# Kernel optimization log

Hardware: AMD Instinct MI355X
Metric: run time of the kernel (lower is better)

Reference implementation:

```python
"""Hybrid macaron residual block with two parallel token mixers merged by per-channel sigmoid gates.

Per layer (pre-RMSNorm everywhere, plain residual adds):
  x <- x + 1/2 * SwiGLU_1(RMSNorm(x))
  h  = RMSNorm(x); one combined input projection h @ w_in whose columns are split into
       [conv GLU input | q | k | v (3 dilation head groups) | conv gate | attention gate]
       branch A: Conformer convolution module (GLU -> causal depthwise conv w=31 -> LayerNorm -> swish -> pointwise)
       branch B: causal LongNet-style dilated sliding-window attention with ALiBi,
                 head groups (window, dilation) = (128,1), (512,4), (2048,16); group outputs for the
                 same head slot merged by their softmax denominators, then projected to D_MODEL
  x <- x + W_o( sigmoid(g_A) * A + sigmoid(g_B) * B )
  x <- x + 1/2 * SwiGLU_2(RMSNorm(x))
final RMSNorm.
Input x: (BATCH, SEQ, D_MODEL) float32. Output: (BATCH, SEQ, D_MODEL).
"""
import jax, jax.numpy as jnp
from jax import lax
import numpy as np

D_MODEL = 1024
BATCH = 8
SEQ = 4096
DEPTH = 1

CONV_CH = D_MODEL
CONV_WIDTH = 31
HEAD_DIM = 128
HEADS_PER_GROUP = 4
ATTN_GROUPS = ((128, 1), (512, 4), (2048, 16))
N_GROUPS = len(ATTN_GROUPS)
N_ATTN_HEADS = HEADS_PER_GROUP * N_GROUPS
ATTN_WIDTH = N_ATTN_HEADS * HEAD_DIM
ATTN_OUT_WIDTH = HEADS_PER_GROUP * HEAD_DIM
BLOCK = 128
D_FF = 2816
EPS = 1e-6
IN_WIDTH = 2 * CONV_CH + 3 * ATTN_WIDTH + 2 * D_MODEL


def _alibi_slopes():
    h = np.arange(1, N_ATTN_HEADS + 1, dtype=np.float32)
    return np.power(np.float32(2.0), -8.0 * h / np.float32(N_ATTN_HEADS)).astype(np.float32)


def rmsnorm(x, g):
    xf = x.astype(jnp.float32)
    y = xf * lax.rsqrt(jnp.mean(xf * xf, axis=-1, keepdims=True) + EPS)
    return (y * g.astype(jnp.float32)).astype(x.dtype)


def swiglu_ffn(h, w_gate, w_up, w_down):
    return (jax.nn.silu(h @ w_gate) * (h @ w_up)) @ w_down


def conformer_conv(u, dw_kernel, dw_bias, ln_gain, ln_bias, w_out):
    a, b = jnp.split(u, 2, axis=-1)
    z = a * jax.nn.sigmoid(b)
    z = lax.conv_general_dilated(
        z, dw_kernel[:, None, :], window_strides=(1,),
        padding=[(CONV_WIDTH - 1, 0)],
        dimension_numbers=('NWC', 'WIO', 'NWC'),
        feature_group_count=CONV_CH) + dw_bias
    zf = z.astype(jnp.float32)
    mu = jnp.mean(zf, axis=-1, keepdims=True)
    var = jnp.mean(jnp.square(zf - mu), axis=-1, keepdims=True)
    zf = (zf - mu) * lax.rsqrt(var + EPS) * ln_gain.astype(jnp.float32) + ln_bias.astype(jnp.float32)
    z = jax.nn.silu(zf).astype(u.dtype)
    return z @ w_out


def dilated_group_attention(q, k, v, slopes, window, dilation):
    """Causal dilated sliding window: query t attends to t - dilation*j, j = 0..window/dilation.
    q, k, v: (B, S, H, E); slopes: (H,). Returns normalised output (B, S, H, E) and
    log softmax denominator (B, S, H) in float32."""
    B, S, H, E = q.shape
    span = window // dilation
    chunk = dilation * BLOCK
    s_pad = -(-S // chunk) * chunk
    L = s_pad // dilation
    nb = L // BLOCK

    def to_blocks(t):
        t = jnp.pad(t, ((0, 0), (0, s_pad - S), (0, 0), (0, 0)))
        t = t.reshape(B, L, dilation, H, E)
        t = t.transpose(0, 3, 2, 1, 4)
        return t.reshape(B, H, dilation, nb, BLOCK, E)

    def with_prev(t):
        prev = jnp.pad(t[:, :, :, :-1], ((0, 0), (0, 0), (0, 0), (1, 0), (0, 0), (0, 0)))
        return jnp.concatenate([prev, t], axis=4)

    qb = to_blocks(q)
    kc = with_prev(to_blocks(k))
    vc = with_prev(to_blocks(v))

    scores = jnp.einsum('bhrnqe,bhrnke->bhrnqk', qb, kc).astype(jnp.float32) * (E ** -0.5)
    qi = jnp.arange(BLOCK)[:, None]
    ki = jnp.arange(2 * BLOCK)[None, :]
    steps = BLOCK + qi - ki
    in_band = (steps >= 0) & (steps <= span)
    first_block = (jnp.arange(nb) == 0)[:, None, None]
    valid = in_band[None] & ~(first_block & (ki < BLOCK)[None])
    bias = -slopes[:, None, None] * (dilation * steps).astype(jnp.float32)
    scores = scores + bias[None, :, None, None]
    scores = jnp.where(valid[None, None, None], scores, -jnp.inf)
    m = jnp.max(scores, axis=-1, keepdims=True)
    p = jnp.exp(scores - m)
    denom = jnp.sum(p, axis=-1, keepdims=True)
    out = jnp.einsum('bhrnqk,bhrnke->bhrnqe', p.astype(vc.dtype), vc).astype(jnp.float32) / denom
    lse = (m + jnp.log(denom))[..., 0]

    out = out.astype(q.dtype).reshape(B, H, dilation, L, E).transpose(0, 3, 2, 1, 4)
    out = out.reshape(B, s_pad, H, E)[:, :S]
    lse = lse.reshape(B, H, dilation, L).transpose(0, 3, 2, 1).reshape(B, s_pad, H)[:, :S]
    return out, lse


def setup_inputs(seed: int = 0) -> dict:
    key = jax.random.key(seed)
    ks = jax.random.split(key, 24)

    def w(k, shape, fan_in):
        return jax.random.normal(k, shape, jnp.float32) * (fan_in ** -0.5)

    def gain(k, shape):
        return 1.0 + 0.02 * jax.random.normal(k, shape, jnp.float32)

    def small(k, shape):
        return 0.02 * jax.random.normal(k, shape, jnp.float32)

    Lr = DEPTH
    return {
        "x": jax.random.normal(ks[0], (BATCH, SEQ, D_MODEL), jnp.float32),
        "ffn1_norm": gain(ks[1], (Lr, D_MODEL)),
        "ffn1_w_gate": w(ks[2], (Lr, D_MODEL, D_FF), D_MODEL),
        "ffn1_w_up": w(ks[3], (Lr, D_MODEL, D_FF), D_MODEL),
        "ffn1_w_down": w(ks[4], (Lr, D_FF, D_MODEL), D_FF),
        "mix_norm": gain(ks[5], (Lr, D_MODEL)),
        "w_in": w(ks[6], (Lr, D_MODEL, IN_WIDTH), D_MODEL),
        "conv_dw_kernel": w(ks[7], (Lr, CONV_WIDTH, CONV_CH), CONV_WIDTH),
        "conv_dw_bias": small(ks[8], (Lr, CONV_CH)),
        "conv_ln_gain": gain(ks[9], (Lr, CONV_CH)),
        "conv_ln_bias": small(ks[10], (Lr, CONV_CH)),
        "conv_w_out": w(ks[11], (Lr, CONV_CH, D_MODEL), CONV_CH),
        "attn_w_out": w(ks[12], (Lr, ATTN_OUT_WIDTH, D_MODEL), ATTN_OUT_WIDTH),
        "w_o": w(ks[13], (Lr, D_MODEL, D_MODEL), D_MODEL),
        "ffn2_norm": gain(ks[14], (Lr, D_MODEL)),
        "ffn2_w_gate": w(ks[15], (Lr, D_MODEL, D_FF), D_MODEL),
        "ffn2_w_up": w(ks[16], (Lr, D_MODEL, D_FF), D_MODEL),
        "ffn2_w_down": w(ks[17], (Lr, D_FF, D_MODEL), D_FF),
        "final_norm": gain(ks[18], (D_MODEL,)),
    }


def reference(x, ffn1_norm, ffn1_w_gate, ffn1_w_up, ffn1_w_down, mix_norm, w_in,
              conv_dw_kernel, conv_dw_bias, conv_ln_gain, conv_ln_bias, conv_w_out,
              attn_w_out, w_o, ffn2_norm, ffn2_w_gate, ffn2_w_up, ffn2_w_down, final_norm):
    B, S, _ = x.shape
    slopes = jnp.asarray(_alibi_slopes())
    split_at = [2 * CONV_CH,
                2 * CONV_CH + ATTN_WIDTH,
                2 * CONV_CH + 2 * ATTN_WIDTH,
                2 * CONV_CH + 3 * ATTN_WIDTH,
                2 * CONV_CH + 3 * ATTN_WIDTH + D_MODEL]
    for l in range(DEPTH):
        x = x + 0.5 * swiglu_ffn(rmsnorm(x, ffn1_norm[l]), ffn1_w_gate[l], ffn1_w_up[l], ffn1_w_down[l])

        h = rmsnorm(x, mix_norm[l])
        proj = h @ w_in[l]
        u_conv, q, k, v, g_conv, g_attn = jnp.split(proj, split_at, axis=-1)

        y_conv = conformer_conv(u_conv, conv_dw_kernel[l], conv_dw_bias[l],
                                conv_ln_gain[l], conv_ln_bias[l], conv_w_out[l])

        q = q.reshape(B, S, N_GROUPS, HEADS_PER_GROUP, HEAD_DIM)
        k = k.reshape(B, S, N_GROUPS, HEADS_PER_GROUP, HEAD_DIM)
        v = v.reshape(B, S, N_GROUPS, HEADS_PER_GROUP, HEAD_DIM)
        outs, lses = [], []
        for gi, (window, dilation) in enumerate(ATTN_GROUPS):
            o_g, lse_g = dilated_group_attention(
                q[:, :, gi], k[:, :, gi], v[:, :, gi],
                slopes[gi * HEADS_PER_GROUP:(gi + 1) * HEADS_PER_GROUP], window, dilation)
            outs.append(o_g)
            lses.append(lse_g)
        outs = jnp.stack(outs, axis=0)
        lam = jax.nn.softmax(jnp.stack(lses, axis=0), axis=0)
        attn = jnp.sum(lam[..., None].astype(outs.dtype) * outs, axis=0)
        y_attn = attn.reshape(B, S, ATTN_OUT_WIDTH) @ attn_w_out[l]

        mixed = jax.nn.sigmoid(g_conv) * y_conv + jax.nn.sigmoid(g_attn) * y_attn
        x = x + mixed @ w_o[l]

        x = x + 0.5 * swiglu_ffn(rmsnorm(x, ffn2_norm[l]), ffn2_w_gate[l], ffn2_w_up[l], ffn2_w_down[l])
    return rmsnorm(x, final_norm)
```

## Files before the change

### kernel.hip

```cpp
#include <hip/hip_runtime.h>
#include <cstdio>
#include <cstdint>
namespace pg8 {
#define PG8_LAS __attribute__((address_space(3)))
typedef unsigned short bf16_t;
typedef short bf16x8 __attribute__((ext_vector_type(8)));
typedef float f32x4 __attribute__((ext_vector_type(4)));
typedef unsigned u32x4 __attribute__((ext_vector_type(4)));
constexpr int BM = 256, BK = 64, HALF = 128, HTB = HALF * BK * 2  , STAGE_BYTES = 8 * HTB, NXCD = 8, WGM = 8;

__host__ __device__ __forceinline__ int lds_byte(int r, int c) { const int st = (r >> 4) * 2 + (c >> 5), rr = r & 15, cc = c & 31, ob = rr * 64 + cc * 2; return st * 1024 + (ob ^ (((ob >> 9) & 1) << 5)); }
__host__ __device__ __forceinline__ void stage_rc(int b, int& R, int& C) { const int st = b / 1024, sb = b % 1024, swz = sb ^ (((sb >> 9) & 1) << 5); R = (st >> 1) * 16 + swz / 64; C = (st & 1) * 32 + (swz % 64) / 2; }
__host__ __device__ __forceinline__ int perm32(int rho) { const int n = rho >> 4, i = rho & 15; return 8 * (i >> 2) + 4 * n + (i & 3); }

struct Unit { int pm, pn; };
struct Gemm { const bf16_t* A; const bf16_t* Bt; int M, N, K; };

struct StaticOrder {
    int nM, nN, nwg, G, c;
    __host__ __device__ void init(int M, int N, int G_, int c_) { nM = M / BM; nN = N / BM; nwg = nM * nN; G = G_; c = c_; }
    __host__ __device__ bool next(int i, Unit& u) const {
        const long L = (long)i * G + c; if (L >= nwg) return false;
        int wgid = (int)L; { const int q = nwg / NXCD, r = nwg % NXCD, xcd = wgid % NXCD, off = wgid / NXCD; wgid = (xcd < r ? xcd * (q + 1) : r * (q + 1) + (xcd - r) * q) + off; }
        const int nig = WGM * nN, gid = wgid / nig, fm = gid * WGM, gsz = (nM - fm) < WGM ? (nM - fm) : WGM;
        u.pm = fm + ((wgid % nig) % gsz); u.pn = (wgid % nig) / gsz; return true;
    }
    __device__ __forceinline__ void a_ready(const Unit&) const {}
    __device__ __forceinline__ void done(const Unit&) const {}
};

typedef float f32x2_t __attribute__((ext_vector_type(2))); typedef __bf16 bf16x2_t __attribute__((ext_vector_type(2)));
__device__ __forceinline__ unsigned cvt_pk_bf16(float lo, float hi) { const f32x2_t v = {lo, hi}; const bf16x2_t b = __builtin_convertvector(v, bf16x2_t); return __builtin_bit_cast(unsigned, b); }
typedef float f32x2 __attribute__((ext_vector_type(2)));
__device__ __forceinline__ float sigmoid_f(float x) { return __builtin_amdgcn_rcpf(1.0f + __builtin_amdgcn_exp2f(-1.4426950408889634f * x)); }
__device__ __forceinline__ float bf_lo(unsigned u) { return __uint_as_float(u << 16); }
__device__ __forceinline__ float bf_hi(unsigned u) { return __uint_as_float(u & 0xffff0000u); }

template <int ACT> struct EpiPair {
    static constexpr bool PERM = true, AFTER_DRAIN = false;
    bf16_t* O; int ldo;
    __device__ __forceinline__ void operator()(const f32x4 (&acc)[2][2][4][2], const Unit& u, int wr, int wc, int fr, int fq) const {
        const int row0 = u.pm * BM + wr * 64 + fr, col0 = u.pn * HALF + wc * 32 + 8 * fq;
#pragma unroll
        for (int ai = 0; ai < 2; ++ai)
#pragma unroll
            for (int m = 0; m < 4; ++m) {
                float v[8];
#pragma unroll
                for (int n = 0; n < 2; ++n)
#pragma unroll
                    for (int i = 0; i < 4; ++i) { const float a = acc[ai][0][m][n][i], b = acc[ai][1][m][n][i];
                        v[n * 4 + i] = (ACT == 0) ? a * sigmoid_f(a) * b : a * sigmoid_f(b); }
                u32x4 w; w.x = cvt_pk_bf16(v[0], v[1]); w.y = cvt_pk_bf16(v[2], v[3]); w.z = cvt_pk_bf16(v[4], v[5]); w.w = cvt_pk_bf16(v[6], v[7]);
                *(u32x4*)(O + (size_t)(row0 + ai * HALF + m * 16) * ldo + col0) = w; }
    }
};
template <bool BASE_BF16> struct EpiResid {
    static constexpr bool PERM = true, AFTER_DRAIN = false;
    const void* base; bf16_t* outb; float alpha;
    __device__ __forceinline__ void operator()(const f32x4 (&acc)[2][2][4][2], const Unit& u, int wr, int wc, int fr, int fq) const {
        const int row0 = u.pm * BM + wr * 64 + fr, col0 = u.pn * BM + wc * 32 + 8 * fq;
#pragma unroll
        for (int ai = 0; ai < 2; ++ai)
#pragma unroll
            for (int m = 0; m < 4; ++m) { const size_t off = (size_t)(row0 + ai * HALF + m * 16) * 1024 + col0;
#pragma unroll
                for (int bj = 0; bj < 2; ++bj) { f32x4 b0, b1;
                    if (BASE_BF16) { const u32x4 r = *(const u32x4*)((const bf16_t*)base + off + bj * HALF);
                        b0 = (f32x4){bf_lo(r.x), bf_hi(r.x), bf_lo(r.y), bf_hi(r.y)}; b1 = (f32x4){bf_lo(r.z), bf_hi(r.z), bf_lo(r.w), bf_hi(r.w)}; }
                    else { b0 = *(const f32x4*)((const float*)base + off + bj * HALF); b1 = *(const f32x4*)((const float*)base + off + bj * HALF + 4); }
                    const f32x4 v0 = b0 + acc[ai][bj][m][0] * alpha, v1 = b1 + acc[ai][bj][m][1] * alpha;
                    u32x4 w; w.x = cvt_pk_bf16(v0[0], v0[1]); w.y = cvt_pk_bf16(v0[2], v0[3]); w.z = cvt_pk_bf16(v1[0], v1[1]); w.w = cvt_pk_bf16(v1[2], v1[3]);
                    *(u32x4*)(outb + off + bj * HALF) = w; } }
    }
};
struct EpiQKV {
    static constexpr bool PERM = true, AFTER_DRAIN = false;
    bf16_t* O; size_t tstride; float qscale;
    __device__ __forceinline__ void operator()(const f32x4 (&acc)[2][2][4][2], const Unit& u, int wr, int wc, int fr, int fq) const {
        const int row0 = u.pm * BM + wr * 64 + fr; const int t = u.pn / 6, ct = u.pn - 6 * t, dsh = 2 * (ct >> 1);
        bf16_t* base = O + (size_t)t * tstride + wc * 32 + 8 * fq; const float sc = (t == 0) ? qscale : 1.0f;
#pragma unroll
        for (int ai = 0; ai < 2; ++ai)
#pragma unroll
            for (int m = 0; m < 4; ++m) { const int row = row0 + ai * HALF + m * 16, b = row >> 12, s = row & 4095;
                const int pos = ((s & ((1 << dsh) - 1)) << (12 - dsh)) + (s >> dsh);
#pragma unroll
                for (int bj = 0; bj < 2; ++bj) { const f32x4 v0 = acc[ai][bj][m][0] * sc, v1 = acc[ai][bj][m][1] * sc;
                    u32x4 w; w.x = cvt_pk_bf16(v0[0], v0[1]); w.y = cvt_pk_bf16(v0[2], v0[3]); w.z = cvt_pk_bf16(v1[0], v1[1]); w.w = cvt_pk_bf16(v1[2], v1[3]);
                    *(u32x4*)(base + ((size_t)((b * 12 + 2 * ct + bj) * 4096 + pos)) * 128) = w; } }
    }
};
struct EpiSig {
    static constexpr bool PERM = true, AFTER_DRAIN = false;
    bf16_t* O; int ldo;
    __device__ __forceinline__ void operator()(const f32x4 (&acc)[2][2][4][2], const Unit& u, int wr, int wc, int fr, int fq) const {
        const int row0 = u.pm * BM + wr * 64 + fr, col0 = u.pn * BM + wc * 32 + 8 * fq;
#pragma unroll
        for (int ai = 0; ai < 2; ++ai)
#pragma unroll
            for (int m = 0; m < 4; ++m) { bf16_t* rowp = O + (size_t)(row0 + ai * HALF + m * 16) * ldo + col0;
#pragma unroll
                for (int bj = 0; bj < 2; ++bj) { float v[8];
#pragma unroll
                    for (int n = 0; n < 2; ++n)
#pragma unroll
                        for (int i = 0; i < 4; ++i) v[n * 4 + i] = sigmoid_f(acc[ai][bj][m][n][i]);
                    u32x4 w; w.x = cvt_pk_bf16(v[0], v[1]); w.y = cvt_pk_bf16(v[2], v[3]); w.z = cvt_pk_bf16(v[4], v[5]); w.w = cvt_pk_bf16(v[6], v[7]);
                    *(u32x4*)(rowp + bj * HALF) = w; } }
    }
};
template <bool HAS_BASE> struct EpiGate {
    static constexpr bool PERM = true, AFTER_DRAIN = false;
    const bf16_t* base; const bf16_t* gate; int ldg; bf16_t* O;
    __device__ __forceinline__ void operator()(const f32x4 (&acc)[2][2][4][2], const Unit& u, int wr, int wc, int fr, int fq) const {
        const int row0 = u.pm * BM + wr * 64 + fr, col0 = u.pn * BM + wc * 32 + 8 * fq;
#pragma unroll
        for (int ai = 0; ai < 2; ++ai)
#pragma unroll
            for (int m = 0; m < 4; ++m) { const size_t r = (size_t)(row0 + ai * HALF + m * 16);
#pragma unroll
                for (int bj = 0; bj < 2; ++bj) {
                    const u32x4 gv = *(const u32x4*)(gate + r * ldg + col0 + bj * HALF);
                    u32x4 bv = (u32x4){0u, 0u, 0u, 0u}; if (HAS_BASE) bv = *(const u32x4*)(base + r * 1024 + col0 + bj * HALF);
                    const f32x4 a0 = acc[ai][bj][m][0], a1 = acc[ai][bj][m][1];
                    float v[8];
                    v[0] = bf_lo(bv.x) + bf_lo(gv.x) * a0[0]; v[1] = bf_hi(bv.x) + bf_hi(gv.x) * a0[1];
                    v[2] = bf_lo(bv.y) + bf_lo(gv.y) * a0[2]; v[3] = bf_hi(bv.y) + bf_hi(gv.y) * a0[3];
                    v[4] = bf_lo(bv.z) + bf_lo(gv.z) * a1[0]; v[5] = bf_hi(bv.z) + bf_hi(gv.z) * a1[1];
                    v[6] = bf_lo(bv.w) + bf_lo(gv.w) * a1[2]; v[7] = bf_hi(bv.w) + bf_hi(gv.w) * a1[3];
                    u32x4 w; w.x = cvt_pk_bf16(v[0], v[1]); w.y = cvt_pk_bf16(v[2], v[3]); w.z = cvt_pk_bf16(v[4], v[5]); w.w = cvt_pk_bf16(v[6], v[7]);
                    *(u32x4*)(O + r * 1024 + col0 + bj * HALF) = w; } }
    }
};

template <class Epi, class Sched, bool ALIGN_EPI = false, bool SP2 = false>
__device__ __forceinline__ void gemm_phase(PG8_LAS unsigned char* lds, const Gemm g, const Sched& S, const Epi& E) {
    const int tid = threadIdx.x, wid = __builtin_amdgcn_readfirstlane(tid >> 6), lane = tid & 63, wr = wid >> 2, wc = wid & 3, fr = lane & 15, fq = lane >> 4;
// ... 64 lines not shown
            PG8_WAIT_V(8); PG8_WAIT_L(0); PG8_BAR; PG8_MMA(0, 0, At, B0); PG8_MMA(0, 1, At, B1); PG8_BAR; PG8_SCHED;
            PG8_LDA(At, 1, 1); PG8_STAGE(PG8_SB(1, 0), b3, voffB); PG8_STAGE(PG8_SB(1, 1), b3 + hstep, voffB); PG8_STAGE(PG8_SA(1, 0), a3, voffA);
            PG8_WAIT_V(8); PG8_WAIT_L(0); PG8_BAR; PG8_MMA(1, 0, At, B0); PG8_MMA(1, 1, At, B1); PG8_BAR; PG8_SCHED;
            } else {
            PG8_LDB(B0, 0, 0); PG8_SCHED; PG8_LDA(At, 0, 0); PG8_STAGE(PG8_SA(1, 1), a1 + hstep, voffA);
            PG8_WAIT_L(8); PG8_BAR; PG8_WAIT_L(0); PG8_MMA(0, 0, At, B0); PG8_BAR; PG8_SCHED;
            PG8_LDB(B1, 0, 1); PG8_STAGE(PG8_SB(0, 0), b2, voffB);
            PG8_BAR; PG8_WAIT_L(0); PG8_MMA(0, 1, At, B1); PG8_BAR;
            PG8_LDA(At, 0, 1); PG8_STAGE(PG8_SA(0, 0), a2, voffA);
            PG8_BAR; PG8_WAIT_L(0); PG8_MMA(1, 0, At, B0); PG8_BAR; PG8_SCHED;
            PG8_STAGE(PG8_SB(0, 1), b2 + hstep, voffB);
            PG8_WAIT_V(6); PG8_BAR; PG8_MMA(1, 1, At, B1); PG8_BAR;
            PG8_LDB(B0, 1, 0); PG8_SCHED; PG8_LDA(At, 1, 0); PG8_STAGE(PG8_SA(0, 1), a2 + hstep, voffA);
            PG8_WAIT_L(8); PG8_BAR; PG8_WAIT_L(0); PG8_MMA(0, 0, At, B0); PG8_BAR; PG8_SCHED;
            PG8_LDB(B1, 1, 1); PG8_STAGE(PG8_SB(1, 0), b3, voffB);
            PG8_BAR; PG8_WAIT_L(0); PG8_MMA(0, 1, At, B1); PG8_BAR;
            PG8_LDA(At, 1, 1); PG8_STAGE(PG8_SA(1, 0), a3, voffA);
            PG8_BAR; PG8_WAIT_L(0); PG8_MMA(1, 0, At, B0); PG8_BAR; PG8_SCHED;
            PG8_STAGE(PG8_SB(1, 1), b3 + hstep, voffB);
            PG8_WAIT_V(6); PG8_BAR; PG8_MMA(1, 1, At, B1); PG8_BAR;
            }
        }
        if constexpr (ALIGN_EPI) { if (wr == 0) PG8_BAR; }
        if constexpr (!Epi::AFTER_DRAIN) { E(acc, cur, wr, wc, fr, fq); S.done(cur); }
        if (!has_next) break;
#pragma unroll
        for (int a = 0; a < 2; ++a)
#pragma unroll
            for (int b = 0; b < 2; ++b)
#pragma unroll
                for (int m = 0; m < 4; ++m)
#pragma unroll
                    for (int n = 0; n < 2; ++n) acc[a][b][m][n] = (f32x4){0.f, 0.f, 0.f, 0.f};
        cur = nxt; cA = nA; cB = nB; ++ui;
        if constexpr (ALIGN_EPI) { if (wr == 1) PG8_BAR; }
    }
    PG8_WAIT_V(0);
    if constexpr (!ALIGN_EPI) { if (wr == 0) PG8_BAR; }
    PG8_BAR;
    if constexpr (Epi::AFTER_DRAIN) { E.fused(acc, cur, wr, wc, fr, fq, lds, wid, lane); S.done(cur); }
#undef PG8_SA
#undef PG8_SB
#undef PG8_STAGE
#undef PG8_LDA
#undef PG8_LDB
#undef PG8_MMA
#undef PG8_WAIT_V
#undef PG8_WAIT_L
#undef PG8_BAR
#undef PG8_SCHED
}
}

#include <hip/hip_cooperative_groups.h>
namespace cg = cooperative_groups;
using pg8::sigmoid_f; using pg8::bf_lo; using pg8::bf_hi;
#define LAS __attribute__((address_space(3)))
typedef unsigned short bf16;
typedef unsigned v4u __attribute__((ext_vector_type(4)));
typedef unsigned v2u __attribute__((ext_vector_type(2)));
typedef float f32x4 __attribute__((ext_vector_type(4)));
typedef float f32x2 __attribute__((ext_vector_type(2)));
typedef short bf16x8 __attribute__((ext_vector_type(8)));
typedef short v4i16_t __attribute__((ext_vector_type(4)));

constexpr int NWAVES = 8, NTHREADS = 512;
constexpr int SEQ = 4096, BATCH = 8, M = BATCH * SEQ, D = 1024, FF = 2816, NIN = 8704, AW = 1536, CW = 31;
constexpr float EPS = 1e-6f;
constexpr size_t MiB = 1u << 20;
constexpr size_t WS_CTL = 0;
constexpr size_t WS_WGU1 = 1 * MiB, WS_WD1 = 12 * MiB, WS_WGU2 = 18 * MiB, WS_WD2 = 29 * MiB, WS_WIN = 35 * MiB, WS_WC = 52 * MiB, WS_WA = 54 * MiB, WS_WO = 55 * MiB;
constexpr size_t WS_H = 58 * MiB;
constexpr size_t WS_ZC = 122 * MiB;
constexpr size_t WS_Q = 186 * MiB;
constexpr size_t WS_K = 282 * MiB;
constexpr size_t WS_V = 378 * MiB;
constexpr size_t WS_LSE = 474 * MiB;
constexpr size_t WS_ATT = 476 * MiB;
constexpr size_t WS_ZG = WS_K;
constexpr size_t WS_G = WS_K;
constexpr size_t WS_T1 = WS_K + 128 * MiB;
constexpr size_t WS_MIX = WS_H;
constexpr size_t WS_A1 = WS_Q;
constexpr size_t WS_END = 508 * MiB;
static_assert(WS_T1 + 64 * MiB <= WS_LSE && WS_A1 + (size_t)M * FF * 2 <= WS_LSE, "ws map");

constexpr int LDS_BYTES = 147456;

__device__ __forceinline__ float wave_sum(float v) {
#pragma unroll
    for (int o = 1; o < 64; o <<= 1) v += __shfl_xor(v, o);
    return v;
}
__device__ __forceinline__ unsigned pk2(float lo, float hi) { return pg8::cvt_pk_bf16(lo, hi); }

__device__ __forceinline__ int dst_row(int map, int n) {
    if (map == 3) { if (n < 1024) map = 1; else if (n < 2048) { map = 2; n -= 1024; } else map = 0; }
    if (map == 0) return n;
    return 256 * (n >> 7) + (n & 127) + (map == 2 ? 128 : 0);
}
__device__ __forceinline__ void transpose_item(const float* W, int K, int N, bf16* WT, int map, LAS float* scr, int item, int lane) {
    const int nblk = N / 32, kb = item / nblk, nb = item % nblk, k0 = 64 * kb, n0 = 32 * nb;
    float wv[32];
#pragma unroll
    for (int i = 0; i < 32; ++i) wv[i] = W[(size_t)(k0 + 2 * i + (lane >> 5)) * N + n0 + (lane & 31)];
#pragma unroll
    for (int i = 0; i < 32; ++i) scr[(2 * i + (lane >> 5)) * 33 + (lane & 31)] = wv[i];
    asm volatile("s_waitcnt lgkmcnt(0)" ::: "memory");
    const int c = lane & 7; const int r0 = dst_row(map, n0);
#pragma unroll
    for (int j = 0; j < 4; ++j) { const int n = (lane >> 3) + 8 * j; const LAS float* s = scr + (8 * c) * 33 + n;
        v4u o; o.x = pk2(s[0 * 33], s[1 * 33]); o.y = pk2(s[2 * 33], s[3 * 33]); o.z = pk2(s[4 * 33], s[5 * 33]); o.w = pk2(s[6 * 33], s[7 * 33]);
        *(v4u*)(WT + (size_t)(r0 + n) * K + k0 + 8 * c) = o; }
    asm volatile("s_waitcnt lgkmcnt(0)" ::: "memory");
}

template <bool OUT_BF16> __device__ __forceinline__ void rms_rows(const float* X, const float* gain, void* out, int gw, int NGW, int lane) {
    f32x4 gv[4];
#pragma unroll
    for (int j = 0; j < 4; ++j) gv[j] = ((const f32x4*)gain)[lane + 64 * j];
    for (int m0 = gw * 4; m0 < M; m0 += NGW * 4) {
        f32x4 v[4][4]; float s[4];
#pragma unroll
        for (int r = 0; r < 4; ++r) { const f32x4* xr = (const f32x4*)(X + (size_t)(m0 + r) * D) + lane;
#pragma unroll
            for (int j = 0; j < 4; ++j) v[r][j] = xr[64 * j]; }
#pragma unroll
        for (int r = 0; r < 4; ++r) { float a = 0.f;
#pragma unroll
            for (int j = 0; j < 4; ++j) a += (v[r][j].x * v[r][j].x + v[r][j].y * v[r][j].y) + (v[r][j].z * v[r][j].z + v[r][j].w * v[r][j].w);
// ... 44 lines not shown
    f32x4 gv[4];
#pragma unroll
    for (int j = 0; j < 4; ++j) gv[j] = ((const f32x4*)gain)[lane + 64 * j];
    for (int m0 = gw * 4; m0 < M; m0 += NGW * 4) {
        v2u raw[4][4]; f32x4 v[4][4]; float s[4];
#pragma unroll
        for (int r = 0; r < 4; ++r) { const v2u* xr = (const v2u*)(Xb + (size_t)(m0 + r) * D) + lane;
#pragma unroll
            for (int j = 0; j < 4; ++j) raw[r][j] = xr[64 * j]; }
#pragma unroll
        for (int r = 0; r < 4; ++r) { float a = 0.f;
#pragma unroll
            for (int j = 0; j < 4; ++j) { v[r][j] = (f32x4){bf_lo(raw[r][j].x), bf_hi(raw[r][j].x), bf_lo(raw[r][j].y), bf_hi(raw[r][j].y)};
                a += (v[r][j].x * v[r][j].x + v[r][j].y * v[r][j].y) + (v[r][j].z * v[r][j].z + v[r][j].w * v[r][j].w); }
            s[r] = a; }
#pragma unroll
        for (int o = 1; o < 64; o <<= 1) {
#pragma unroll
            for (int r = 0; r < 4; ++r) s[r] += __shfl_xor(s[r], o); }
#pragma unroll
        for (int r = 0; r < 4; ++r) { const float rstd = 1.0f / sqrtf(s[r] * (1.0f / D) + EPS); f32x4* o = (f32x4*)(out + (size_t)(m0 + r) * D) + lane;
#pragma unroll
            for (int j = 0; j < 4; ++j) o[64 * j] = v[r][j] * rstd * gv[j]; }
    }
}

constexpr int CT = 16;
__device__ __forceinline__ void conv_phase(const bf16* Zg, const float* dwk, const float* dwb, const float* lng, const float* lnb, bf16* ZC, LAS float* red, int vcu, int G) {
    const int tid = threadIdx.x, lane = tid & 63, wave = tid >> 6, c = 2 * tid;
    float w0[CW], w1[CW];
#pragma unroll
    for (int j = 0; j < CW; ++j) { const f32x2 t = *(const f32x2*)(dwk + j * D + c); w0[j] = t.x; w1[j] = t.y; }
    const f32x2 bb = *(const f32x2*)(dwb + c), gg = *(const f32x2*)(lng + c), lb = *(const f32x2*)(lnb + c);
    constexpr int NT = M / CT; const int tpb = (NT + G - 1) / G; const int tb = vcu * tpb; int te = tb + tpb; if (te > NT) te = NT;
    if (tb >= te) return;
    float z0[CT + CW - 1], z1[CT + CW - 1]; unsigned nx[CT];
    { const int t0 = tb * CT, s0 = t0 & (SEQ - 1);
#pragma unroll
        for (int i = 0; i < CT + CW - 1; ++i) { const bool valid = (s0 + i - (CW - 1)) >= 0; unsigned pk = 0u;
            if (valid) pk = *(const unsigned*)(Zg + (size_t)(t0 + i - (CW - 1)) * D + c);
            z0[i] = bf_lo(pk); z1[i] = bf_hi(pk); } }
    for (int tile = tb; tile < te; ++tile) {
        const int t0 = tile * CT; const bool more = (tile + 1 < te);
        if (more) {
#pragma unroll
            for (int i = 0; i < CT; ++i) nx[i] = *(const unsigned*)(Zg + (size_t)(t0 + CT + i) * D + c); }
// ... 219 lines not shown
        unsigned nloc = b.st[0], nx = b.st[1];
        if (nloc == 0u) { xcd_barrier_complete(bar, b.x, nloc, nx); b.st[0] = nloc; b.st[1] = nx; }
        const unsigned old = xb_add(&bar[XB_XSUB(b.x)], 1u);
        const unsigned gen = old / nloc;
        if (old + 1u == (gen + 1u) * nloc) {
            __builtin_amdgcn_fence(__ATOMIC_RELEASE, "agent");
            asm volatile("s_waitcnt vmcnt(0)" ::: "memory");
            const unsigned og = xb_add(&bar[XB_TOP], 1u);
            const unsigned tg = og / nx;
            if (og + 1u == (tg + 1u) * nx) xb_add(&bar[XB_TOPGEN], 1u);
            else XB_SPIN(xb_ld(&bar[XB_TOPGEN]) == tg, bar);
            __builtin_amdgcn_fence(__ATOMIC_ACQUIRE, "agent");
            xb_add(&bar[XB_XGEN(b.x)], 1u);
            asm volatile("s_waitcnt vmcnt(0)" ::: "memory");
        } else {
            XB_SPIN(xb_ld(&bar[XB_XGEN(b.x)]) == gen, bar);
            __builtin_amdgcn_fence(__ATOMIC_ACQUIRE, "agent");
            asm volatile("s_waitcnt vmcnt(0)" ::: "memory");
        }
    }
    __syncthreads();
}

struct Args { const float* in[19]; float* out; unsigned char* ws; int ph_lo, ph_hi; };
#ifndef MK_MULTI
#define MK_MULTI 0
#endif
#if MK_MULTI
#define GRID_SYNC() do { } while (0)
#else
#ifndef MK_CG
#define MK_CG 0
#endif
#if MK_CG
#define GRID_SYNC() do { __threadfence(); cg::this_grid().sync(); } while (0)
#else
#define GRID_SYNC() xcd_barrier(xbar)
#endif
#endif

__global__ void __launch_bounds__(NTHREADS, 2) fwd_kernel(Args args) {
    extern __shared__ __attribute__((aligned(16))) unsigned char lds_raw[];
    LAS unsigned char* lds = (LAS unsigned char*)lds_raw;
    const int tid = threadIdx.x, lane = tid & 63, wave = __builtin_amdgcn_readfirstlane(tid >> 6);
    const int G = gridDim.x, bx = blockIdx.x; const int vcu = (G % 8 == 0) ? (bx % 8) * (G / 8) + bx / 8 : bx;
    const int gw = vcu * NWAVES + wave, NGW = G * NWAVES;
    unsigned char* ws = args.ws;
#if !MK_MULTI && !MK_CG
    volatile LAS unsigned* xst = (volatile LAS unsigned*)(lds + LDS_BYTES - 128);
    if (tid < 2) xst[tid] = 0u;
    __syncthreads();
    XcdBarrier xbar = xcd_barrier_post((unsigned*)(ws + WS_CTL), xst);
#endif
    const float* x = args.in[0];
    float* X = args.out; bf16* XB = (bf16*)args.out;
    bf16* Wgu1 = (bf16*)(ws + WS_WGU1); bf16* Wd1 = (bf16*)(ws + WS_WD1); bf16* Wgu2 = (bf16*)(ws + WS_WGU2); bf16* Wd2 = (bf16*)(ws + WS_WD2);
    bf16* Win = (bf16*)(ws + WS_WIN); bf16* Wc = (bf16*)(ws + WS_WC); bf16* Wa = (bf16*)(ws + WS_WA); bf16* Wo = (bf16*)(ws + WS_WO);
    bf16* H = (bf16*)(ws + WS_H); bf16* ZC = (bf16*)(ws + WS_ZC); bf16* Qb = (bf16*)(ws + WS_Q); bf16* Kb = (bf16*)(ws + WS_K); bf16* Vb = (bf16*)(ws + WS_V);
    float* LSE = (float*)(ws + WS_LSE); bf16* ATT = (bf16*)(ws + WS_ATT); bf16* ZG = (bf16*)(ws + WS_ZG); bf16* GT = (bf16*)(ws + WS_G);
    bf16* T1 = (bf16*)(ws + WS_T1); bf16* MIX = (bf16*)(ws + WS_MIX); bf16* A1 = (bf16*)(ws + WS_A1);
    const int lo = args.ph_lo, hi = args.ph_hi;
#define IN(k) (lo <= (k) && (k) < hi)
#define SEAM(k) do { if (IN(k) && IN((k) + 1)) GRID_SYNC(); } while (0)
#define GEMM_PHASE(EPI, Aptr, Bptr, Nn, Kk, ...) do { pg8::Gemm g_{Aptr, Bptr, M, Nn, Kk}; pg8::StaticOrder S_; S_.init(M, Nn, G, bx); EPI E_{__VA_ARGS__}; \
        pg8::gemm_phase<EPI, pg8::StaticOrder, true, true>(lds, g_, S_, E_); } while (0)

    if (IN(0)) {
        LAS float* scr = (LAS float*)(lds + wave * 16384);
        constexpr int I_GU = 16 * 88, I_DN = 44 * 32, I_IN = 16 * 272, I_C = 16 * 32, I_A = 8 * 32;
        constexpr int NITEMS = 6 * I_GU + I_IN + 2 * I_C + I_A;
        static_assert(I_DN == I_GU, "items");
        for (int it = gw; it < NITEMS; it += NGW) {
            int r = it;
            if (r < I_GU) { transpose_item(args.in[2], D, FF, Wgu1, 1, scr, r, lane); continue; } r -= I_GU;
            if (r < I_GU) { transpose_item(args.in[3], D, FF, Wgu1, 2, scr, r, lane); continue; } r -= I_GU;
            if (r < I_GU) { transpose_item(args.in[4], FF, D, Wd1, 0, scr, r, lane); continue; } r -= I_GU;
            if (r < I_GU) { transpose_item(args.in[15], D, FF, Wgu2, 1, scr, r, lane); continue; } r -= I_GU;
            if (r < I_GU) { transpose_item(args.in[16], D, FF, Wgu2, 2, scr, r, lane); continue; } r -= I_GU;
            if (r < I_GU) { transpose_item(args.in[17], FF, D, Wd2, 0, scr, r, lane); continue; } r -= I_GU;
            if (r < I_IN) { transpose_item(args.in[6], D, NIN, Win, 3, scr, r, lane); continue; } r -= I_IN;
            if (r < I_C) { transpose_item(args.in[11], D, D, Wc, 0, scr, r, lane); continue; } r -= I_C;
            if (r < I_A) { transpose_item(args.in[12], 512, D, Wa, 0, scr, r, lane); continue; } r -= I_A;
            transpose_item(args.in[13], D, D, Wo, 0, scr, r, lane);
        }
        rms_rows<true>(x, args.in[1], H, gw, NGW, lane);
        __syncthreads();
    }
    SEAM(0);
    if (IN(1)) GEMM_PHASE(pg8::EpiPair<0>, H, Wgu1, 2 * FF, D, A1, FF);
    SEAM(1);
    if (IN(2)) GEMM_PHASE(pg8::EpiResid<false>, A1, Wd1, D, FF, x, XB, 0.5f);
    SEAM(2);
    if (IN(3)) rms_rows_bb(XB, args.in[5], H, gw, NGW, lane);
    SEAM(3);
    if (IN(4)) GEMM_PHASE(pg8::EpiPair<1>, H, Win, 2048, D, ZG, D);
    SEAM(4);
    if (IN(5)) conv_phase(ZG, args.in[7], args.in[8], args.in[9], args.in[10], ZC, (LAS float*)lds, vcu, G);
    SEAM(5);
    if (IN(6)) GEMM_PHASE(pg8::EpiQKV, H, Win + (size_t)2048 * D, 3 * AW, D, Qb, (size_t)(WS_K - WS_Q) / 2, 0.08838834764831845f * 1.4426950408889634f);
    SEAM(6);
    if (IN(7)) attn_phase(lds, Qb, Kb, Vb, Qb, LSE, vcu, G);
    SEAM(7);
    if (IN(8)) { merge_rows(Qb, LSE, ATT, gw, NGW, lane); __syncthreads(); }
    if (IN(8)) GEMM_PHASE(pg8::EpiSig, H, Win + (size_t)6656 * D, 2048, D, GT, 2048);
    SEAM(8);
    if (IN(9)) GEMM_PHASE(pg8::EpiGate<false>, ZC, Wc, D, D, nullptr, GT, 2048, T1);
    if (IN(10)) GEMM_PHASE(pg8::EpiGate<true>, ATT, Wa, D, 512, T1, GT + 1024, 2048, MIX);
    SEAM(10);
    if (IN(11)) GEMM_PHASE(pg8::EpiResid<true>, MIX, Wo, D, D, XB, XB, 1.0f);
    SEAM(11);
    if (IN(12)) rms_rows_bb(XB, args.in[14], H, gw, NGW, lane);
    SEAM(12);
    if (IN(13)) GEMM_PHASE(pg8::EpiPair<0>, H, Wgu2, 2 * FF, D, A1, FF);
    SEAM(13);
    if (IN(14)) GEMM_PHASE(pg8::EpiResid<true>, A1, Wd2, D, FF, XB, H, 0.5f);
    SEAM(14);
    if (IN(15)) rms_rows_b(H, args.in[18], X, gw, NGW, lane);
#undef IN
#undef SEAM
}
constexpr int NPHASES = 16;

extern "C" void kernel_launch(void* const* d_in, const int* in_sizes, int n_in, void* d_out, int out_size, void* d_ws, size_t ws_size, hipStream_t stream) {
    static int grid = 0;
    if (grid == 0) {
        if (n_in != 19 || out_size != M * D || ws_size < WS_END) { fprintf(stderr, "kernel_launch: unexpected shapes (n_in %d out %d ws %zu)\n", n_in, out_size, ws_size); grid = -1; return; }
        int dev = 0, cus = 0, per_cu = 0;
        hipGetDevice(&dev); hipDeviceGetAttribute(&cus, hipDeviceAttributeMultiprocessorCount, dev);
        if (hipFuncSetAttribute((const void*)fwd_kernel, hipFuncAttributeMaxDynamicSharedMemorySize, LDS_BYTES) != hipSuccess) { fprintf(stderr, "kernel_launch: hipFuncSetAttribute failed\n"); grid = -1; return; }
        if (hipOccupancyMaxActiveBlocksPerMultiprocessor(&per_cu, (const void*)fwd_kernel, NTHREADS, LDS_BYTES) != hipSuccess || per_cu < 1) { fprintf(stderr, "kernel_launch: occupancy query says %d\n", per_cu); per_cu = 1; }
        (void)hipGetLastError();
        if (per_cu > 1) per_cu = 1;
        grid = cus * per_cu;
    }
    if (grid < 0) return;
    Args a{};
    for (int i = 0; i < 19; ++i) a.in[i] = (const float*)d_in[i];
    a.out = (float*)d_out; a.ws = (unsigned char*)d_ws;
#if MK_MULTI
    for (int p = 0; p < NPHASES; ++p) { a.ph_lo = p; a.ph_hi = p + 1; hipLaunchKernelGGL(fwd_kernel, dim3(grid), dim3(NTHREADS), LDS_BYTES, stream, a); }
#else
    a.ph_lo = 0; a.ph_hi = NPHASES;
#if MK_CG
    void* kargs[] = {&a};
// ... 9 lines not shown
```

Baseline: 1.974 ms.

## Fold RMSNorm gains into weights and row scales into GEMM epilogues

```diff
diff --git a/kernel.hip b/kernel.hip
--- a/kernel.hip
+++ b/kernel.hip
@@ -39,17 +39,18 @@
 template <int ACT> struct EpiPair {
     static constexpr bool PERM = true, AFTER_DRAIN = false;
     bf16_t* O; int ldo;
-    __device__ __forceinline__ void operator()(const f32x4 (&acc)[2][2][4][2], const Unit& u, int wr, int wc, int fr, int fq) const {
+    __device__ __forceinline__ void operator()(const f32x4 (&acc)[2][2][4][2], const Unit& u, int wr, int wc, int fr, int fq, int ui, PG8_LAS unsigned char* lds) const {
+        const PG8_LAS float* rs = (const PG8_LAS float*)(lds + 131072);
         const int row0 = u.pm * BM + wr * 64 + fr, col0 = u.pn * HALF + wc * 32 + 8 * fq;
 #pragma unroll
         for (int ai = 0; ai < 2; ++ai)
 #pragma unroll
-            for (int m = 0; m < 4; ++m) {
+            for (int m = 0; m < 4; ++m) { const float rsv = rs[ui * 256 + ai * HALF + wr * 64 + m * 16 + fr];
                 float v[8];
 #pragma unroll
                 for (int n = 0; n < 2; ++n)
 #pragma unroll
-                    for (int i = 0; i < 4; ++i) { const float a = acc[ai][0][m][n][i], b = acc[ai][1][m][n][i];
+                    for (int i = 0; i < 4; ++i) { const float a = acc[ai][0][m][n][i] * rsv, b = acc[ai][1][m][n][i] * rsv;
                         v[n * 4 + i] = (ACT == 0) ? a * sigmoid_f(a) * b : a * sigmoid_f(b); }
                 u32x4 w; w.x = cvt_pk_bf16(v[0], v[1]); w.y = cvt_pk_bf16(v[2], v[3]); w.z = cvt_pk_bf16(v[4], v[5]); w.w = cvt_pk_bf16(v[6], v[7]);
                 *(u32x4*)(O + (size_t)(row0 + ai * HALF + m * 16) * ldo + col0) = w; }
@@ -57,13 +58,13 @@
 };
 template <bool BASE_BF16> struct EpiResid {
     static constexpr bool PERM = true, AFTER_DRAIN = false;
-    const void* base; bf16_t* outb; float alpha;
-    __device__ __forceinline__ void operator()(const f32x4 (&acc)[2][2][4][2], const Unit& u, int wr, int wc, int fr, int fq) const {
+    const void* base; bf16_t* outb; float* ss; float alpha;
+    __device__ __forceinline__ void operator()(const f32x4 (&acc)[2][2][4][2], const Unit& u, int wr, int wc, int fr, int fq, int, PG8_LAS unsigned char*) const {
         const int row0 = u.pm * BM + wr * 64 + fr, col0 = u.pn * BM + wc * 32 + 8 * fq;
 #pragma unroll
         for (int ai = 0; ai < 2; ++ai)
 #pragma unroll
-            for (int m = 0; m < 4; ++m) { const size_t off = (size_t)(row0 + ai * HALF + m * 16) * 1024 + col0;
+            for (int m = 0; m < 4; ++m) { const size_t off = (size_t)(row0 + ai * HALF + m * 16) * 1024 + col0; float sq = 0.f;
 #pragma unroll
                 for (int bj = 0; bj < 2; ++bj) { f32x4 b0, b1;
                     if (BASE_BF16) { const u32x4 r = *(const u32x4*)((const bf16_t*)base + off + bj * HALF);
@@ -71,20 +72,25 @@
                     else { b0 = *(const f32x4*)((const float*)base + off + bj * HALF); b1 = *(const f32x4*)((const float*)base + off + bj * HALF + 4); }
                     const f32x4 v0 = b0 + acc[ai][bj][m][0] * alpha, v1 = b1 + acc[ai][bj][m][1] * alpha;
                     u32x4 w; w.x = cvt_pk_bf16(v0[0], v0[1]); w.y = cvt_pk_bf16(v0[2], v0[3]); w.z = cvt_pk_bf16(v1[0], v1[1]); w.w = cvt_pk_bf16(v1[2], v1[3]);
-                    *(u32x4*)(outb + off + bj * HALF) = w; } }
+                    *(u32x4*)(outb + off + bj * HALF) = w;
+                    { const float r0 = bf_lo(w.x), r1 = bf_hi(w.x), r2 = bf_lo(w.y), r3 = bf_hi(w.y), r4 = bf_lo(w.z), r5 = bf_hi(w.z), r6 = bf_lo(w.w), r7 = bf_hi(w.w);
+                      sq += ((r0 * r0 + r1 * r1) + (r2 * r2 + r3 * r3)) + ((r4 * r4 + r5 * r5) + (r6 * r6 + r7 * r7)); } }
+                if (ss) { sq += __shfl_xor(sq, 16); sq += __shfl_xor(sq, 32); if (fq == 0) ss[(size_t)(row0 + ai * HALF + m * 16) * 16 + u.pn * 4 + wc] = sq; } }
     }
 };
 struct EpiQKV {
     static constexpr bool PERM = true, AFTER_DRAIN = false;
     bf16_t* O; size_t tstride; float qscale;
-    __device__ __forceinline__ void operator()(const f32x4 (&acc)[2][2][4][2], const Unit& u, int wr, int wc, int fr, int fq) const {
+    __device__ __forceinline__ void operator()(const f32x4 (&acc)[2][2][4][2], const Unit& u, int wr, int wc, int fr, int fq, int ui, PG8_LAS unsigned char* lds) const {
+        const PG8_LAS float* rs = (const PG8_LAS float*)(lds + 131072);
         const int row0 = u.pm * BM + wr * 64 + fr; const int t = u.pn / 6, ct = u.pn - 6 * t, dsh = 2 * (ct >> 1);
-        bf16_t* base = O + (size_t)t * tstride + wc * 32 + 8 * fq; const float sc = (t == 0) ? qscale : 1.0f;
+        bf16_t* base = O + (size_t)t * tstride + wc * 32 + 8 * fq; const float sc0 = (t == 0) ? qscale : 1.0f;
 #pragma unroll
         for (int ai = 0; ai < 2; ++ai)
 #pragma unroll
             for (int m = 0; m < 4; ++m) { const int row = row0 + ai * HALF + m * 16, b = row >> 12, s = row & 4095;
                 const int pos = ((s & ((1 << dsh) - 1)) << (12 - dsh)) + (s >> dsh);
+                const float sc = sc0 * rs[ui * 256 + ai * HALF + wr * 64 + m * 16 + fr];
 #pragma unroll
                 for (int bj = 0; bj < 2; ++bj) { const f32x4 v0 = acc[ai][bj][m][0] * sc, v1 = acc[ai][bj][m][1] * sc;
                     u32x4 w; w.x = cvt_pk_bf16(v0[0], v0[1]); w.y = cvt_pk_bf16(v0[2], v0[3]); w.z = cvt_pk_bf16(v1[0], v1[1]); w.w = cvt_pk_bf16(v1[2], v1[3]);
@@ -94,18 +100,19 @@
 struct EpiSig {
     static constexpr bool PERM = true, AFTER_DRAIN = false;
     bf16_t* O; int ldo;
-    __device__ __forceinline__ void operator()(const f32x4 (&acc)[2][2][4][2], const Unit& u, int wr, int wc, int fr, int fq) const {
+    __device__ __forceinline__ void operator()(const f32x4 (&acc)[2][2][4][2], const Unit& u, int wr, int wc, int fr, int fq, int ui, PG8_LAS unsigned char* lds) const {
+        const PG8_LAS float* rs = (const PG8_LAS float*)(lds + 131072);
         const int row0 = u.pm * BM + wr * 64 + fr, col0 = u.pn * BM + wc * 32 + 8 * fq;
 #pragma unroll
         for (int ai = 0; ai < 2; ++ai)
 #pragma unroll
-            for (int m = 0; m < 4; ++m) { bf16_t* rowp = O + (size_t)(row0 + ai * HALF + m * 16) * ldo + col0;
+            for (int m = 0; m < 4; ++m) { bf16_t* rowp = O + (size_t)(row0 + ai * HALF + m * 16) * ldo + col0; const float rsv = rs[ui * 256 + ai * HALF + wr * 64 + m * 16 + fr];
 #pragma unroll
                 for (int bj = 0; bj < 2; ++bj) { float v[8];
 #pragma unroll
                     for (int n = 0; n < 2; ++n)
 #pragma unroll
-                        for (int i = 0; i < 4; ++i) v[n * 4 + i] = sigmoid_f(acc[ai][bj][m][n][i]);
+                        for (int i = 0; i < 4; ++i) v[n * 4 + i] = sigmoid_f(acc[ai][bj][m][n][i] * rsv);
                     u32x4 w; w.x = cvt_pk_bf16(v[0], v[1]); w.y = cvt_pk_bf16(v[2], v[3]); w.z = cvt_pk_bf16(v[4], v[5]); w.w = cvt_pk_bf16(v[6], v[7]);
                     *(u32x4*)(rowp + bj * HALF) = w; } }
     }
@@ -113,7 +120,7 @@
 template <bool HAS_BASE> struct EpiGate {
     static constexpr bool PERM = true, AFTER_DRAIN = false;
     const bf16_t* base; const bf16_t* gate; int ldg; bf16_t* O;
-    __device__ __forceinline__ void operator()(const f32x4 (&acc)[2][2][4][2], const Unit& u, int wr, int wc, int fr, int fq) const {
+    __device__ __forceinline__ void operator()(const f32x4 (&acc)[2][2][4][2], const Unit& u, int wr, int wc, int fr, int fq, int, PG8_LAS unsigned char*) const {
         const int row0 = u.pm * BM + wr * 64 + fr, col0 = u.pn * BM + wc * 32 + 8 * fq;
 #pragma unroll
         for (int ai = 0; ai < 2; ++ai)
@@ -224,7 +231,7 @@
             }
         }
         if constexpr (ALIGN_EPI) { if (wr == 0) PG8_BAR; }
-        if constexpr (!Epi::AFTER_DRAIN) { E(acc, cur, wr, wc, fr, fq); S.done(cur); }
+        if constexpr (!Epi::AFTER_DRAIN) { E(acc, cur, wr, wc, fr, fq, ui, lds); S.done(cur); }
         if (!has_next) break;
 #pragma unroll
         for (int a = 0; a < 2; ++a)
@@ -271,6 +278,7 @@
 constexpr float EPS = 1e-6f;
 constexpr size_t MiB = 1u << 20;
 constexpr size_t WS_CTL = 0;
+constexpr size_t WS_SS = 256 * 1024;
 constexpr size_t WS_WGU1 = 1 * MiB, WS_WD1 = 12 * MiB, WS_WGU2 = 18 * MiB, WS_WD2 = 29 * MiB, WS_WIN = 35 * MiB, WS_WC = 52 * MiB, WS_WA = 54 * MiB, WS_WO = 55 * MiB;
 constexpr size_t WS_H = 58 * MiB;
 constexpr size_t WS_ZC = 122 * MiB;
@@ -284,7 +292,8 @@
 constexpr size_t WS_T1 = WS_K + 128 * MiB;
 constexpr size_t WS_MIX = WS_H;
 constexpr size_t WS_A1 = WS_Q;
-constexpr size_t WS_END = 508 * MiB;
+constexpr size_t WS_SSP = 508 * MiB;
+constexpr size_t WS_END = 512 * MiB;
 static_assert(WS_T1 + 64 * MiB <= WS_LSE && WS_A1 + (size_t)M * FF * 2 <= WS_LSE, "ws map");
 
 constexpr int LDS_BYTES = 147456;
@@ -301,13 +310,13 @@
     if (map == 0) return n;
     return 256 * (n >> 7) + (n & 127) + (map == 2 ? 128 : 0);
 }
-__device__ __forceinline__ void transpose_item(const float* W, int K, int N, bf16* WT, int map, LAS float* scr, int item, int lane) {
+__device__ __forceinline__ void transpose_item(const float* W, int K, int N, bf16* WT, int map, LAS float* scr, int item, int lane, const float* gain = nullptr) {
     const int nblk = N / 32, kb = item / nblk, nb = item % nblk, k0 = 64 * kb, n0 = 32 * nb;
     float wv[32];
 #pragma unroll
     for (int i = 0; i < 32; ++i) wv[i] = W[(size_t)(k0 + 2 * i + (lane >> 5)) * N + n0 + (lane & 31)];
 #pragma unroll
-    for (int i = 0; i < 32; ++i) scr[(2 * i + (lane >> 5)) * 33 + (lane & 31)] = wv[i];
+    for (int i = 0; i < 32; ++i) scr[(2 * i + (lane >> 5)) * 33 + (lane & 31)] = wv[i] * (gain ? gain[k0 + 2 * i + (lane >> 5)] : 1.0f);
     asm volatile("s_waitcnt lgkmcnt(0)" ::: "memory");
     const int c = lane & 7; const int r0 = dst_row(map, n0);
 #pragma unroll
@@ -398,6 +407,30 @@
         for (int r = 0; r < 4; ++r) { const float rstd = 1.0f / sqrtf(s[r] * (1.0f / D) + EPS); f32x4* o = (f32x4*)(out + (size_t)(m0 + r) * D) + lane;
 #pragma unroll
             for (int j = 0; j < 4; ++j) o[64 * j] = v[r][j] * rstd * gv[j]; }
+    }
+}
+
+__device__ __forceinline__ void raw_rows(const float* X, bf16* out, float* ss, int gw, int NGW, int lane) {
+    for (int m0 = gw * 4; m0 < M; m0 += NGW * 4) {
+        f32x4 v[4][4]; float s[4];
+#pragma unroll
+        for (int r = 0; r < 4; ++r) { const f32x4* xr = (const f32x4*)(X + (size_t)(m0 + r) * D) + lane;
+#pragma unroll
+            for (int j = 0; j < 4; ++j) v[r][j] = xr[64 * j]; }
+#pragma unroll
+        for (int r = 0; r < 4; ++r) { float a = 0.f;
+#pragma unroll
+            for (int j = 0; j < 4; ++j) a += (v[r][j].x * v[r][j].x + v[r][j].y * v[r][j].y) + (v[r][j].z * v[r][j].z + v[r][j].w * v[r][j].w);
+            s[r] = a; }
+#pragma unroll
+        for (int o = 1; o < 64; o <<= 1) {
+#pragma unroll
+            for (int r = 0; r < 4; ++r) s[r] += __shfl_xor(s[r], o); }
+#pragma unroll
+        for (int r = 0; r < 4; ++r) { if (lane == 0) ss[m0 + r] = s[r];
+            v2u* o8 = (v2u*)(out + (size_t)(m0 + r) * D) + lane;
+#pragma unroll
+            for (int j = 0; j < 4; ++j) { v2u w; w.x = pk2(v[r][j].x, v[r][j].y); w.y = pk2(v[r][j].z, v[r][j].w); o8[64 * j] = w; } }
     }
 }
 
@@ -663,6 +696,23 @@
     __syncthreads();
 }
 
+template <int NP> __device__ __forceinline__ void fill_rstab(LAS unsigned char* lds, const float* ssp, int N, int G, int bx, int tid) {
+    LAS float* rstab = (LAS float*)(lds + 131072); LAS int* pmtab = (LAS int*)(lds + 131072 + 12288);
+    pg8::StaticOrder S0; S0.init(M, N, G, bx); pg8::Unit u0; int nu = 0;
+    for (; nu < 12 && S0.next(nu, u0); ++nu) if (tid == 0) pmtab[nu] = u0.pm;
+    __syncthreads();
+    float sv[6];
+#pragma unroll
+    for (int k = 0; k < 6; ++k) { const int ri = tid + 512 * k; sv[k] = 0.f;
+        if (ri < nu * 256) { const float* p = ssp + (size_t)(pmtab[ri >> 8] * 256 + (ri & 255)) * NP;
+            if (NP == 16) { const f32x4 a = *(const f32x4*)p, b = *(const f32x4*)(p + 4), c = *(const f32x4*)(p + 8), d = *(const f32x4*)(p + 12);
+                sv[k] = (((a.x + a.y) + (a.z + a.w)) + ((b.x + b.y) + (b.z + b.w))) + (((c.x + c.y) + (c.z + c.w)) + ((d.x + d.y) + (d.z + d.w))); }
+            else sv[k] = p[0]; } }
+#pragma unroll
+    for (int k = 0; k < 6; ++k) { const int ri = tid + 512 * k; if (ri < nu * 256) rstab[ri] = __builtin_amdgcn_rsqf(sv[k] * (1.0f / 1024.0f) + EPS); }
+    __syncthreads();
+}
+
 struct Args { const float* in[19]; float* out; unsigned char* ws; int ph_lo, ph_hi; };
 #ifndef MK_MULTI
 #define MK_MULTI 0
@@ -695,16 +745,35 @@
 #endif
     const float* x = args.in[0];
     float* X = args.out; bf16* XB = (bf16*)args.out;
-    bf16* Wgu1 = (bf16*)(ws + WS_WGU1); bf16* Wd1 = (bf16*)(ws + WS_WD1); bf16* Wgu2 = (bf16*)(ws + WS_WGU2); bf16* Wd2 = (bf16*)(ws + WS_WD2);
-    bf16* Win = (bf16*)(ws + WS_WIN); bf16* Wc = (bf16*)(ws + WS_WC); bf16* Wa = (bf16*)(ws + WS_WA); bf16* Wo = (bf16*)(ws + WS_WO);
-    bf16* H = (bf16*)(ws + WS_H); bf16* ZC = (bf16*)(ws + WS_ZC); bf16* Qb = (bf16*)(ws + WS_Q); bf16* Kb = (bf16*)(ws + WS_K); bf16* Vb = (bf16*)(ws + WS_V);
-    float* LSE = (float*)(ws + WS_LSE); bf16* ATT = (bf16*)(ws + WS_ATT); bf16* ZG = (bf16*)(ws + WS_ZG); bf16* GT = (bf16*)(ws + WS_G);
-    bf16* T1 = (bf16*)(ws + WS_T1); bf16* MIX = (bf16*)(ws + WS_MIX); bf16* A1 = (bf16*)(ws + WS_A1);
+#define Wgu1 ((bf16*)(ws + WS_WGU1))
+#define Wd1 ((bf16*)(ws + WS_WD1))
+#define Wgu2 ((bf16*)(ws + WS_WGU2))
+#define Wd2 ((bf16*)(ws + WS_WD2))
+#define Win ((bf16*)(ws + WS_WIN))
+#define Wc ((bf16*)(ws + WS_WC))
+#define Wa ((bf16*)(ws + WS_WA))
+#define Wo ((bf16*)(ws + WS_WO))
+#define H ((bf16*)(ws + WS_H))
+#define ZC ((bf16*)(ws + WS_ZC))
+#define Qb ((bf16*)(ws + WS_Q))
+#define Kb ((bf16*)(ws + WS_K))
+#define Vb ((bf16*)(ws + WS_V))
+#define LSE ((float*)(ws + WS_LSE))
+#define ATT ((bf16*)(ws + WS_ATT))
+#define ZG ((bf16*)(ws + WS_ZG))
+#define GT ((bf16*)(ws + WS_G))
+#define T1 ((bf16*)(ws + WS_T1))
+#define MIX ((bf16*)(ws + WS_MIX))
+#define A1 ((bf16*)(ws + WS_A1))
+#define SS1 ((float*)(ws + WS_SS))
+#define SS2 ((float*)(ws + WS_SSP))
+#define SS3 ((float*)(ws + WS_SSP) + (size_t)M * 16)
     const int lo = args.ph_lo, hi = args.ph_hi;
 #define IN(k) (lo <= (k) && (k) < hi)
 #define SEAM(k) do { if (IN(k) && IN((k) + 1)) GRID_SYNC(); } while (0)
 #define GEMM_PHASE(EPI, Aptr, Bptr, Nn, Kk, ...) do { pg8::Gemm g_{Aptr, Bptr, M, Nn, Kk}; pg8::StaticOrder S_; S_.init(M, Nn, G, bx); EPI E_{__VA_ARGS__}; \
         pg8::gemm_phase<EPI, pg8::StaticOrder, true, true>(lds, g_, S_, E_); } while (0)
+#define GEMM_PHASE_RS(SSp, NP, EPI, Aptr, Bptr, Nn, Kk, ...) do { fill_rstab<NP>(lds, SSp, Nn, G, bx, tid); GEMM_PHASE(EPI, Aptr, Bptr, Nn, Kk, __VA_ARGS__); } while (0)
 
     if (IN(0)) {
         LAS float* scr = (LAS float*)(lds + wave * 16384);
@@ -713,54 +782,73 @@
         static_assert(I_DN == I_GU, "items");
         for (int it = gw; it < NITEMS; it += NGW) {
             int r = it;
-            if (r < I_GU) { transpose_item(args.in[2], D, FF, Wgu1, 1, scr, r, lane); continue; } r -= I_GU;
-            if (r < I_GU) { transpose_item(args.in[3], D, FF, Wgu1, 2, scr, r, lane); continue; } r -= I_GU;
+            if (r < I_GU) { transpose_item(args.in[2], D, FF, Wgu1, 1, scr, r, lane, args.in[1]); continue; } r -= I_GU;
+            if (r < I_GU) { transpose_item(args.in[3], D, FF, Wgu1, 2, scr, r, lane, args.in[1]); continue; } r -= I_GU;
             if (r < I_GU) { transpose_item(args.in[4], FF, D, Wd1, 0, scr, r, lane); continue; } r -= I_GU;
-            if (r < I_GU) { transpose_item(args.in[15], D, FF, Wgu2, 1, scr, r, lane); continue; } r -= I_GU;
-            if (r < I_GU) { transpose_item(args.in[16], D, FF, Wgu2, 2, scr, r, lane); continue; } r -= I_GU;
+            if (r < I_GU) { transpose_item(args.in[15], D, FF, Wgu2, 1, scr, r, lane, args.in[14]); continue; } r -= I_GU;
+            if (r < I_GU) { transpose_item(args.in[16], D, FF, Wgu2, 2, scr, r, lane, args.in[14]); continue; } r -= I_GU;
             if (r < I_GU) { transpose_item(args.in[17], FF, D, Wd2, 0, scr, r, lane); continue; } r -= I_GU;
-            if (r < I_IN) { transpose_item(args.in[6], D, NIN, Win, 3, scr, r, lane); continue; } r -= I_IN;
+            if (r < I_IN) { transpose_item(args.in[6], D, NIN, Win, 3, scr, r, lane, args.in[5]); continue; } r -= I_IN;
             if (r < I_C) { transpose_item(args.in[11], D, D, Wc, 0, scr, r, lane); continue; } r -= I_C;
             if (r < I_A) { transpose_item(args.in[12], 512, D, Wa, 0, scr, r, lane); continue; } r -= I_A;
             transpose_item(args.in[13], D, D, Wo, 0, scr, r, lane);
         }
-        rms_rows<true>(x, args.in[1], H, gw, NGW, lane);
+        raw_rows(x, H, SS1, gw, NGW, lane);
         __syncthreads();
     }
     SEAM(0);
-    if (IN(1)) GEMM_PHASE(pg8::EpiPair<0>, H, Wgu1, 2 * FF, D, A1, FF);
+    if (IN(1)) GEMM_PHASE_RS(SS1, 1, pg8::EpiPair<0>, H, Wgu1, 2 * FF, D, A1, FF);
     SEAM(1);
-    if (IN(2)) GEMM_PHASE(pg8::EpiResid<false>, A1, Wd1, D, FF, x, XB, 0.5f);
+    if (IN(2)) GEMM_PHASE(pg8::EpiResid<false>, A1, Wd1, D, FF, x, XB, SS2, 0.5f);
     SEAM(2);
-    if (IN(3)) rms_rows_bb(XB, args.in[5], H, gw, NGW, lane);
+    if (IN(3)) GEMM_PHASE_RS(SS2, 16, pg8::EpiPair<1>, XB, Win, 2048, D, ZG, D);
     SEAM(3);
-    if (IN(4)) GEMM_PHASE(pg8::EpiPair<1>, H, Win, 2048, D, ZG, D);
+    if (IN(4)) conv_phase(ZG, args.in[7], args.in[8], args.in[9], args.in[10], ZC, (LAS float*)lds, vcu, G);
     SEAM(4);
-    if (IN(5)) conv_phase(ZG, args.in[7], args.in[8], args.in[9], args.in[10], ZC, (LAS float*)lds, vcu, G);
+    if (IN(5)) GEMM_PHASE_RS(SS2, 16, pg8::EpiQKV, XB, Win + (size_t)2048 * D, 3 * AW, D, Qb, (size_t)(WS_K - WS_Q) / 2, 0.08838834764831845f * 1.4426950408889634f);
     SEAM(5);
-    if (IN(6)) GEMM_PHASE(pg8::EpiQKV, H, Win + (size_t)2048 * D, 3 * AW, D, Qb, (size_t)(WS_K - WS_Q) / 2, 0.08838834764831845f * 1.4426950408889634f);
+    if (IN(6)) attn_phase(lds, Qb, Kb, Vb, Qb, LSE, vcu, G);
     SEAM(6);
-    if (IN(7)) attn_phase(lds, Qb, Kb, Vb, Qb, LSE, vcu, G);
+    if (IN(7)) { merge_rows(Qb, LSE, ATT, gw, NGW, lane); __syncthreads(); }
+    if (IN(7)) GEMM_PHASE_RS(SS2, 16, pg8::EpiSig, XB, Win + (size_t)6656 * D, 2048, D, GT, 2048);
     SEAM(7);
-    if (IN(8)) { merge_rows(Qb, LSE, ATT, gw, NGW, lane); __syncthreads(); }
-    if (IN(8)) GEMM_PHASE(pg8::EpiSig, H, Win + (size_t)6656 * D, 2048, D, GT, 2048);
-    SEAM(8);
-    if (IN(9)) GEMM_PHASE(pg8::EpiGate<false>, ZC, Wc, D, D, nullptr, GT, 2048, T1);
-    if (IN(10)) GEMM_PHASE(pg8::EpiGate<true>, ATT, Wa, D, 512, T1, GT + 1024, 2048, MIX);
+    if (IN(8)) GEMM_PHASE(pg8::EpiGate<false>, ZC, Wc, D, D, nullptr, GT, 2048, T1);
+    if (IN(9)) GEMM_PHASE(pg8::EpiGate<true>, ATT, Wa, D, 512, T1, GT + 1024, 2048, MIX);
+    SEAM(9);
+    if (IN(10)) GEMM_PHASE(pg8::EpiResid<true>, MIX, Wo, D, D, XB, XB, SS3, 1.0f);
     SEAM(10);
-    if (IN(11)) GEMM_PHASE(pg8::EpiResid<true>, MIX, Wo, D, D, XB, XB, 1.0f);
+    if (IN(11)) GEMM_PHASE_RS(SS3, 16, pg8::EpiPair<0>, XB, Wgu2, 2 * FF, D, A1, FF);
     SEAM(11);
-    if (IN(12)) rms_rows_bb(XB, args.in[14], H, gw, NGW, lane);
+    if (IN(12)) GEMM_PHASE(pg8::EpiResid<true>, A1, Wd2, D, FF, XB, H, nullptr, 0.5f);
     SEAM(12);
-    if (IN(13)) GEMM_PHASE(pg8::EpiPair<0>, H, Wgu2, 2 * FF, D, A1, FF);
-    SEAM(13);
-    if (IN(14)) GEMM_PHASE(pg8::EpiResid<true>, A1, Wd2, D, FF, XB, H, 0.5f);
-    SEAM(14);
-    if (IN(15)) rms_rows_b(H, args.in[18], X, gw, NGW, lane);
+    if (IN(13)) rms_rows_b(H, args.in[18], X, gw, NGW, lane);
 #undef IN
+#undef Wgu1
+#undef Wd1
+#undef Wgu2
+#undef Wd2
+#undef Win
+#undef Wc
+#undef Wa
+#undef Wo
+#undef H
+#undef ZC
+#undef Qb
+#undef Kb
+#undef Vb
+#undef LSE
+#undef ATT
+#undef ZG
+#undef GT
+#undef T1
+#undef MIX
+#undef A1
+#undef SS1
+#undef SS2
+#undef SS3
 #undef SEAM
 }
-constexpr int NPHASES = 16;
+constexpr int NPHASES = 14;
 
 extern "C" void kernel_launch(void* const* d_in, const int* in_sizes, int n_in, void* d_out, int out_size, void* d_ws, size_t ws_size, hipStream_t stream) {
     static int grid = 0;
```

Result: no change. 1.946 ms (-1.4%).
